# Kernel optimization log

Measured on AMD Instinct MI355X. Metric: run time of the kernel, lower is better.

## Reference

```python
"""Hybrid diffusion / flow-matching backbone layer over latent tokens with a context prefix.

Each trunk layer has two pre-norm residual sub-layers, both adaLN-modulated (shift, scale, gate
from SiLU(cond) through a per-layer linear map):
  1. parallel token mixers on one combined input projection:
       - bidirectional HGRN2 gated linear recurrence (state expansion, per-layer forget lower bound,
         chunkwise form); each latent scan starts from its direction's final context state
       - FNet Fourier mixing: real part of the 2-D DFT over (positions, group channels), 4 groups
     each branch projected to D_MODEL, merged by per-channel sigmoid gates, then one output projection
  2. PEER product-key retrieval of single-neuron experts.
Context tokens use the same weights, are modulated by c_ctx and only read context tokens.
A final RMSNorm is applied to the latent stream.

Inputs : x (BATCH, SEQ, D_MODEL), c (BATCH, D_MODEL), ctx (BATCH, CTX_LEN, D_MODEL), c_ctx (D_MODEL,)
         plus per-layer parameters (see setup_inputs).
Output : latent stream (BATCH, SEQ, D_MODEL).
"""
import jax, jax.numpy as jnp
from jax import lax

D_MODEL = 1024
BATCH = 8
SEQ = 4096
DEPTH = 1

CTX_LEN = 256
EPS = 1e-6
HG_HEADS = 4
HG_DK = 128
HG_DV = 128
HG_WIDTH = HG_HEADS * HG_DK
CHUNK = 64
FT_GROUPS = 4
FT_GROUP_W = 128
FT_WIDTH = FT_GROUPS * FT_GROUP_W
IN_COLS = 5 * HG_WIDTH + FT_WIDTH + 2 * D_MODEL
SPLIT_POINTS = (HG_WIDTH, 2 * HG_WIDTH, 3 * HG_WIDTH, 4 * HG_WIDTH, 5 * HG_WIDTH,
                5 * HG_WIDTH + FT_WIDTH, 5 * HG_WIDTH + FT_WIDTH + D_MODEL)
PEER_HEADS = 8
PEER_NKEYS = 128
PEER_EXPERTS = PEER_NKEYS * PEER_NKEYS
PEER_DKEY = 256
PEER_TOPK = 16
PEER_TOKEN_BLOCK = 128


def _rmsnorm(x, g):
    x32 = x.astype(jnp.float32)
    y = x32 * lax.rsqrt(jnp.mean(x32 * x32, axis=-1, keepdims=True) + EPS)
    return y.astype(x.dtype) * g


def _modulate(x, g, shift, scale):
    return _rmsnorm(x, g) * (1.0 + scale) + shift


def _heads(t, n_heads):
    b, l, _ = t.shape
    return t.reshape(b, l, n_heads, -1).transpose(0, 2, 1, 3)


def _flip(t):
    return jnp.flip(t, axis=2)


def _forget(z, lb):
    return lb + (1.0 - lb) * jax.nn.sigmoid(_heads(z, HG_HEADS).astype(jnp.float32))


def _hgrn2_scan(q, f, v, s0):
    """HGRN2 recurrence S_t = diag(f_t) S_{t-1} + (1 - f_t) i_t^T, o_t = S_t^T q_t, chunkwise.
    q, f: (B, H, L, DK); v: (B, H, L, DV); s0: (B, H, DK, DV). Returns o (B,H,L,DV) f32, final state."""
    b_, h_, l_, dk = q.shape
    n = l_ // CHUNK
    f32 = jnp.float32
    rs = lambda t: t.reshape(b_, h_, n, CHUNK, t.shape[-1])
    q32 = rs(q.astype(f32) * (dk ** -0.5))
    logf = rs(jnp.log(f))
    k = rs(1.0 - f)
    v32 = rs(v.astype(f32))
    b = jnp.cumsum(logf, axis=3)
    b_mid = b[:, :, :, CHUNK // 2 - 1:CHUNK // 2, :]
    b_last = b[:, :, :, -1:, :]
    a = jnp.einsum('bhnik,bhnjk->bhnij', q32 * jnp.exp(b - b_mid), k * jnp.exp(b_mid - b))
    mask = jnp.tril(jnp.ones((CHUNK, CHUNK), dtype=bool))
    a = jnp.where(mask, a, 0.0)
    o_intra = jnp.einsum('bhnij,bhnjv->bhniv', a, v32)
    q_dec = q32 * jnp.exp(b)
    k_dec = k * jnp.exp(b_last - b)
    decay = jnp.exp(b_last[:, :, :, 0, :])

    def step(s, xs):
        qd, kd, vc, dc = xs
        o = jnp.einsum('bhck,bhkv->bhcv', qd, s)
        s = dc[..., None] * s + jnp.einsum('bhck,bhcv->bhkv', kd, vc)
        return s, o

    xs = (jnp.moveaxis(q_dec, 2, 0), jnp.moveaxis(k_dec, 2, 0),
          jnp.moveaxis(v32, 2, 0), jnp.moveaxis(decay, 2, 0))
    s_final, o_inter = lax.scan(step, s0.astype(f32), xs)
    o = o_intra + jnp.moveaxis(o_inter, 0, 2)
    return o.reshape(b_, h_, l_, -1), s_final


def _hgrn2_final_state(f, v):
    """Final HGRN2 state of a scan from zero state: sum_s diag(prod_{r>s} f_r)(1 - f_s) v_s^T."""
    b = jnp.cumsum(jnp.log(f), axis=2)
    k_dec = (1.0 - f) * jnp.exp(b[:, :, -1:, :] - b)
    return jnp.einsum('bhlk,bhlv->bhkv', k_dec, v.astype(jnp.float32))


def _fourier(t):
    """Real part of the 2-D DFT over (positions, group channels) for each channel group."""
    b_, l_, _ = t.shape
    t32 = t.astype(jnp.float32).reshape(b_, l_, FT_GROUPS, FT_GROUP_W)
    y = jnp.fft.fftn(t32, axes=(1, 3), norm='ortho').real
    return y.reshape(b_, l_, FT_WIDTH).astype(t.dtype)


def _merge(o_hg, zg, zft, zgh, zgf, hg_norm_g, w_hg_out, w_ft_out, w_out):
    """Branch outputs -> D_MODEL each, per-channel sigmoid gates, single output projection."""
    dt = zg.dtype
    o = o_hg * lax.rsqrt(jnp.mean(o_hg * o_hg, axis=-1, keepdims=True) + EPS) * hg_norm_g[:, None, :]
    b_, h_, l_, dv = o.shape
    o = o.transpose(0, 2, 1, 3).reshape(b_, l_, h_ * dv).astype(dt) * jax.nn.silu(zg)
    y_hg = o @ w_hg_out
    y_ft = _fourier(zft) @ w_ft_out
    y = jax.nn.sigmoid(zgh) * y_hg + jax.nn.sigmoid(zgf) * y_ft
    return y @ w_out


def _peer(u, w_q, sub_keys, u_tab, v_tab):
    """PEER: 8 heads, product keys (2 x 128 sub-keys), top-16 per half, top-16 of 256, softmax."""
    b_, l_, d = u.shape
    xt = u.reshape(-1, PEER_TOKEN_BLOCK, d)

    def block(xb):
        t = xb.shape[0]
        q = (xb @ w_q).reshape(t, PEER_HEADS, 2, PEER_DKEY // 2)
        s = jnp.einsum('thpk,hpnk->thpn', q, sub_keys).astype(jnp.float32)
        sv, si = lax.top_k(s, PEER_TOPK)
        cand = sv[:, :, 0, :, None] + sv[:, :, 1, None, :]
        cidx = si[:, :, 0, :, None] * PEER_NKEYS + si[:, :, 1, None, :]
        cv, ci = lax.top_k(cand.reshape(t, PEER_HEADS, PEER_TOPK * PEER_TOPK), PEER_TOPK)
        eidx = jnp.take_along_axis(cidx.reshape(t, PEER_HEADS, PEER_TOPK * PEER_TOPK), ci, axis=-1)
        gates = jax.nn.softmax(cv, axis=-1)
        ue = jnp.take(u_tab, eidx, axis=0)
        act = jax.nn.gelu(jnp.einsum('thkd,td->thk', ue, xb), approximate=False)
        ve = jnp.take(v_tab, eidx, axis=0)
        w = (gates * act.astype(jnp.float32)).astype(v_tab.dtype)
        return jnp.einsum('thk,thkd->td', w, ve)

    return lax.map(block, xt).reshape(b_, l_, d)


def setup_inputs(seed: int = 0) -> dict:
    key = jax.random.key(seed)
    ks = jax.random.split(key, 20)
    nrm = lambda k, shape, s: jax.random.normal(k, shape, jnp.float32) * s
    return {
        "x": nrm(ks[0], (BATCH, SEQ, D_MODEL), 1.0),
        "c": nrm(ks[1], (BATCH, D_MODEL), 1.0),
        "ctx": nrm(ks[2], (BATCH, CTX_LEN, D_MODEL), 1.0),
        "c_ctx": nrm(ks[3], (D_MODEL,), 1.0),
        "w_ada": nrm(ks[4], (DEPTH, D_MODEL, 6 * D_MODEL), 0.5 * D_MODEL ** -0.5),
        "b_ada": nrm(ks[5], (DEPTH, 6 * D_MODEL), 0.02),
        "norm_mix_g": 1.0 + nrm(ks[6], (DEPTH, D_MODEL), 0.02),
        "norm_ffn_g": 1.0 + nrm(ks[7], (DEPTH, D_MODEL), 0.02),
        "w_in": nrm(ks[8], (DEPTH, D_MODEL, IN_COLS), D_MODEL ** -0.5),
        "hg_lb_f": nrm(ks[9], (DEPTH + 1, HG_WIDTH), 0.1),
        "hg_lb_b": nrm(ks[10], (DEPTH + 1, HG_WIDTH), 0.1),
        "hg_norm_g": 1.0 + nrm(ks[11], (DEPTH, HG_HEADS, HG_DV), 0.02),
        "w_hg_out": nrm(ks[12], (DEPTH, HG_WIDTH, D_MODEL), HG_WIDTH ** -0.5),
        "w_ft_out": nrm(ks[13], (DEPTH, FT_WIDTH, D_MODEL), FT_WIDTH ** -0.5),
        "w_out": nrm(ks[14], (DEPTH, D_MODEL, D_MODEL), D_MODEL ** -0.5),
        "peer_w_q": nrm(ks[15], (DEPTH, D_MODEL, PEER_HEADS * PEER_DKEY), D_MODEL ** -0.5),
        "peer_sub_keys": nrm(ks[16], (DEPTH, PEER_HEADS, 2, PEER_NKEYS, PEER_DKEY // 2), (PEER_DKEY // 2) ** -0.5),
        "peer_u": nrm(ks[17], (DEPTH, PEER_EXPERTS, D_MODEL), D_MODEL ** -0.5),
        "peer_v": nrm(ks[18], (DEPTH, PEER_EXPERTS, D_MODEL), PEER_HEADS ** -0.5),
        "final_norm_g": 1.0 + nrm(ks[19], (D_MODEL,), 0.02),
    }


def reference(x, c, ctx, c_ctx, w_ada, b_ada, norm_mix_g, norm_ffn_g, w_in, hg_lb_f, hg_lb_b,
              hg_norm_g, w_hg_out, w_ft_out, w_out, peer_w_q, peer_sub_keys, peer_u, peer_v,
              final_norm_g):
    lb_f_all = jnp.cumsum(jax.nn.softmax(hg_lb_f.astype(jnp.float32), axis=0), axis=0)
    lb_b_all = jnp.cumsum(jax.nn.softmax(hg_lb_b.astype(jnp.float32), axis=0), axis=0)
    h, hc = x, ctx
    for l in range(DEPTH):
        lb_f = lb_f_all[l].reshape(HG_HEADS, 1, HG_DK)
        lb_b = lb_b_all[l].reshape(HG_HEADS, 1, HG_DK)
        mod = jax.nn.silu(c) @ w_ada[l] + b_ada[l]
        sh1, sc1, g1, sh2, sc2, g2 = jnp.split(mod[:, None, :], 6, axis=-1)
        modc = jax.nn.silu(c_ctx) @ w_ada[l] + b_ada[l]
        sh1c, sc1c, g1c, sh2c, sc2c, g2c = jnp.split(modc, 6)

        uc = _modulate(hc, norm_mix_g[l], sh1c, sc1c)
        if l < DEPTH - 1:
            qc, ffc, fbc, ic, gc, ftc, ghc, gfc = jnp.split(uc @ w_in[l], SPLIT_POINTS, axis=-1)
            ffc, fbc = _forget(ffc, lb_f), _forget(fbc, lb_b)
            vc, qch = _heads(ic, HG_HEADS), _heads(qc, HG_HEADS)
            zeros = jnp.zeros((hc.shape[0], HG_HEADS, HG_DK, HG_DV), jnp.float32)
            oc_f, s_f = _hgrn2_scan(qch, ffc, vc, zeros)
            oc_b, s_b = _hgrn2_scan(_flip(qch), _flip(fbc), _flip(vc), zeros)
            hc = hc + g1c * _merge(oc_f + _flip(oc_b), gc, ftc, ghc, gfc,
                                   hg_norm_g[l], w_hg_out[l], w_ft_out[l], w_out[l])
            hc = hc + g2c * _peer(_modulate(hc, norm_ffn_g[l], sh2c, sc2c),
                                  peer_w_q[l], peer_sub_keys[l], peer_u[l], peer_v[l])
        else:
            ffc, fbc, ic = jnp.split(uc @ w_in[l][:, HG_WIDTH:4 * HG_WIDTH], 3, axis=-1)
            vc = _heads(ic, HG_HEADS)
            s_f = _hgrn2_final_state(_forget(ffc, lb_f), vc)
            s_b = _hgrn2_final_state(_flip(_forget(fbc, lb_b)), _flip(vc))

        u = _modulate(h, norm_mix_g[l], sh1, sc1)
        q, ff, fb, i, g, ft, gh, gf = jnp.split(u @ w_in[l], SPLIT_POINTS, axis=-1)
        qh, vh = _heads(q, HG_HEADS), _heads(i, HG_HEADS)
        o_f, _ = _hgrn2_scan(qh, _forget(ff, lb_f), vh, s_f)
        o_b, _ = _hgrn2_scan(_flip(qh), _flip(_forget(fb, lb_b)), _flip(vh), s_b)
        h = h + g1 * _merge(o_f + _flip(o_b), g, ft, gh, gf,
                            hg_norm_g[l], w_hg_out[l], w_ft_out[l], w_out[l])
        h = h + g2 * _peer(_modulate(h, norm_ffn_g[l], sh2, sc2),
                           peer_w_q[l], peer_sub_keys[l], peer_u[l], peer_v[l])
    return _rmsnorm(h, final_norm_g)
```

## Files before the change

### kernel.hip

```cpp
#include <hip/hip_runtime.h>
#include <hip/hip_cooperative_groups.h>
#include <cstdio>
#include <cstdint>
namespace cg = cooperative_groups;
#define LAS __attribute__((address_space(3)))
namespace pg8 {
#define PG8_LAS __attribute__((address_space(3)))
typedef _Float16 f16x8 __attribute__((ext_vector_type(8)));
typedef float f32x4 __attribute__((ext_vector_type(4)));
typedef unsigned u32x4 __attribute__((ext_vector_type(4)));
typedef unsigned u32x2 __attribute__((ext_vector_type(2)));
constexpr int BM = 256, BK = 64, HALF = 128, HTB = HALF * BK * 2, STAGE_BYTES = 8 * HTB, NXCD = 8, WGM = 8;

__host__ __device__ __forceinline__ int lds_byte(int r, int c) { const int st = (r >> 4) * 2 + (c >> 5), rr = r & 15, cc = c & 31, ob = rr * 64 + cc * 2; return st * 1024 + (ob ^ (((ob >> 9) & 1) << 5)); }
__host__ __device__ __forceinline__ void stage_rc(int b, int& R, int& C) { const int st = b / 1024, sb = b % 1024, swz = sb ^ (((sb >> 9) & 1) << 5); R = (st >> 1) * 16 + swz / 64; C = (st & 1) * 32 + (swz % 64) / 2; }
__host__ __device__ __forceinline__ int perm32(int rho) { const int n = rho >> 4, i = rho & 15; return 8 * (i >> 2) + 4 * n + (i & 3); }

struct Unit { int pm, pn; };
struct Gemm { const void* A; const void* Bt; int lda, ldb, K; };

struct TileOrder {
    int nM, nN, nwg, G, c, rep;
    __device__ void init(int nM_, int nN_, int G_, int c_, int rep_ = 1) { nM = nM_; nN = nN_; nwg = nM * nN; G = G_; c = c_; rep = rep_; }
    __device__ bool map(long L, Unit& u) const {
// ... 151 lines not shown
        if (nloc == 0u) { xcd_barrier_complete(bar, b.x, nloc, nx); b.st[0] = nloc; b.st[1] = nx; }
        const unsigned old = xb_add(&bar[XB_XSUB(b.x)], 1u);
        const unsigned gen = old / nloc;
        if (old + 1u == (gen + 1u) * nloc) {
            __builtin_amdgcn_fence(__ATOMIC_RELEASE, "agent");
            asm volatile("s_waitcnt vmcnt(0)" ::: "memory");
            const unsigned og = xb_add(&bar[XB_TOP], 1u);
            const unsigned tg = og / nx;
            if (og + 1u == (tg + 1u) * nx) xb_add(&bar[XB_TOPGEN], 1u);
            else XB_SPIN(xb_ld(&bar[XB_TOPGEN]) == tg, bar);
            __builtin_amdgcn_fence(__ATOMIC_ACQUIRE, "agent");
            xb_add(&bar[XB_XGEN(b.x)], 1u);
            asm volatile("s_waitcnt vmcnt(0)" ::: "memory");
        } else {
            XB_SPIN(xb_ld(&bar[XB_XGEN(b.x)]) == gen, bar);
            __builtin_amdgcn_fence(__ATOMIC_ACQUIRE, "agent");
            asm volatile("s_waitcnt vmcnt(0)" ::: "memory");
        }
    }
    __syncthreads();
}

typedef _Float16 h16;
typedef h16 h16x2 __attribute__((ext_vector_type(2)));
typedef h16 h16x4 __attribute__((ext_vector_type(4)));
typedef h16 h16x8 __attribute__((ext_vector_type(8)));
typedef float f32x4 __attribute__((ext_vector_type(4)));
typedef float f32x2 __attribute__((ext_vector_type(2)));
typedef unsigned u32x4 __attribute__((ext_vector_type(4)));
typedef unsigned u32x2 __attribute__((ext_vector_type(2)));

constexpr int D = 1024, NB = 8, SEQ = 4096, T = NB * SEQ, LC = 256, TC = NB * LC, TALL = T + TC;
constexpr int NTHREADS = 512;
constexpr int LDS_BYTES = 136 * 1024;
constexpr float EPS = 1e-6f;
constexpr size_t MiB = (size_t)1 << 20;
constexpr size_t OFF_CTL = 0;
constexpr size_t OFF_MOD = 64 * 1024;
constexpr size_t OFF_LB = 320 * 1024;
constexpr size_t OFF_WA = 1 * MiB;
constexpr size_t OFF_WG = 6 * MiB;
constexpr size_t OFF_WF = 10 * MiB;
constexpr size_t OFF_WHG = 12 * MiB;
constexpr size_t OFF_WFT = 13 * MiB;
constexpr size_t OFF_WOUT = 14 * MiB;
constexpr size_t OFF_WS = 16 * MiB;
constexpr size_t OFF_UALL = 20 * MiB;
constexpr size_t OFF_OF = 88 * MiB;
constexpr size_t OFF_OB = 120 * MiB;
constexpr size_t OFF_FTT = 152 * MiB;
constexpr size_t OFF_Q = 216 * MiB;
constexpr size_t OFF_LF = 248 * MiB;
constexpr size_t OFF_LBK = 282 * MiB;
constexpr size_t OFF_V = 316 * MiB;
constexpr size_t OFF_G = 350 * MiB;
constexpr size_t OFF_Y1 = 382 * MiB;
constexpr size_t OFF_DFT256 = 512 * 1024;
constexpr size_t OFF_YFT = 446 * MiB;
constexpr size_t OFF_USTATE = 446 * MiB;
constexpr size_t OFF_DLOG = 460 * MiB;
constexpr size_t WS_NEED = 510 * MiB;
constexpr size_t OFF_GH = 216 * MiB;
constexpr size_t OFF_GF = 280 * MiB;
constexpr size_t OFF_Y = 152 * MiB;
constexpr size_t OFF_U2 = 20 * MiB;
constexpr size_t OFF_TU = 478 * MiB;
constexpr size_t OFF_TV = 494 * MiB;
constexpr size_t OFF_QX = 120 * MiB;
constexpr size_t OFF_SU = 768 * 1024;
constexpr size_t OFF_SV = 832 * 1024;
constexpr size_t OFF_SX = 205 * MiB;
constexpr size_t OFF_SC = 216 * MiB;
constexpr size_t OFF_EIDX = 152 * MiB;
constexpr size_t OFF_GATE = 168 * MiB;
constexpr size_t OFF_W = 184 * MiB;
constexpr size_t OFF_PSS = 200 * MiB;
constexpr size_t OFF_PACT = 216 * MiB;
constexpr size_t OFF_H2 = 216 * MiB;
constexpr int CTL_RANK = 4096;
constexpr size_t CTL_ZERO_BYTES = 32 * 1024;

struct Params { const float* in[20]; float* out; unsigned char* ws; int ph_lo, ph_hi; };

__device__ __forceinline__ unsigned pk2(float a, float b) { h16x2 v = {(h16)a, (h16)b}; return __builtin_bit_cast(unsigned, v); }
__device__ __forceinline__ float wave_sum(float v) {
#pragma unroll
    for (int o = 32; o >= 1; o >>= 1) v += __shfl_xor(v, o);
    return v; }
__device__ __forceinline__ float sigmoidf_(float z) { return 1.0f / (1.0f + __expf(-z)); }

constexpr int N_MOD = 192, N_LB = 1, N_TRA = 640, N_TRG = 512, N_TRHG = 128, N_TRFT = 128, N_TROUT = 256, N_WF = 128, N_WSF = 256, N_DFT = 1;
constexpr int P0_TOTAL = N_MOD + N_LB + N_TRA + N_TRG + N_TRHG + N_TRFT + N_TROUT + N_WF + N_WSF + N_DFT;

__device__ __forceinline__ void p0_mod(const Params& p, LAS float* sm, int idx) {
    const int tid = threadIdx.x;
    for (int i = tid; i < 9 * 1024; i += NTHREADS) { const int r = i >> 10, k = i & 1023; const float c = (r < 8) ? p.in[1][r * 1024 + k] : p.in[3][k]; sm[i] = c / (1.0f + __expf(-c)); }
    __syncthreads();
    const int col = tid & 31, ks = tid >> 5;
    float acc[9];
#pragma unroll
    for (int r = 0; r < 9; ++r) acc[r] = 0.f;
    const float* w = p.in[4] + (size_t)(ks * 64) * 6144 + idx * 32 + col;
#pragma unroll 8
    for (int k = 0; k < 64; ++k) { const float wv = w[(size_t)k * 6144];
#pragma unroll
        for (int r = 0; r < 9; ++r) acc[r] += sm[r * 1024 + ks * 64 + k] * wv; }
    LAS float* red = sm + 9 * 1024;
#pragma unroll
    for (int r = 0; r < 9; ++r) red[(ks * 9 + r) * 32 + col] = acc[r];
    __syncthreads();
    float* mod = (float*)(p.ws + OFF_MOD);
// ... 498 lines not shown
}

__device__ __forceinline__ void a1_prepass(const Params& p) {
    const int wave = threadIdx.x >> 6, lane = threadIdx.x & 63;
    const h16* OF = (const h16*)(p.ws + OFF_OF); const h16* OB = (const h16*)(p.ws + OFF_OB); h16* G = (h16*)(p.ws + OFF_G);
    const float* hgn = p.in[11];
    for (int t = blockIdx.x * 8 + wave; t < T; t += gridDim.x * 8) {
        const size_t off = (size_t)t * 512 + lane * 8;
        const h16x8 a = *(const h16x8*)(OF + off), bq = *(const h16x8*)(OB + off), g = *(const h16x8*)(G + off);
        float o[8]; float ss = 0.f;
#pragma unroll
        for (int j = 0; j < 8; ++j) { o[j] = (float)a[j] + (float)bq[j]; ss += o[j] * o[j]; }
        ss += __shfl_xor(ss, 1); ss += __shfl_xor(ss, 2); ss += __shfl_xor(ss, 4); ss += __shfl_xor(ss, 8);
        const float rstd = rsqrtf(ss * (1.0f / 128.0f) + EPS);
        float r[8];
#pragma unroll
        for (int j = 0; j < 8; ++j) r[j] = o[j] * rstd * hgn[lane * 8 + j] * (float)g[j];
        u32x4 w; w.x = pk2(r[0], r[1]); w.y = pk2(r[2], r[3]); w.z = pk2(r[4], r[5]); w.w = pk2(r[6], r[7]);
        *(u32x4*)(G + off) = w;
    }
}

__device__ __forceinline__ void convert_tables(const Params& p) {
    const int wave = threadIdx.x >> 6, lane = threadIdx.x & 63;
    for (int r2 = blockIdx.x * 8 + wave; r2 < 2 * 16384; r2 += gridDim.x * 8) {
        const int tb = r2 >> 14, e = r2 & 16383;
        const float* src = (tb ? p.in[18] : p.in[17]) + (size_t)e * D + lane * 16;
        f32x4 v[4]; float amax = 0.f;
#pragma unroll
        for (int j = 0; j < 4; ++j) { v[j] = *(const f32x4*)(src + 4 * j); amax = fmaxf(amax, fmaxf(fmaxf(fabsf(v[j].x), fabsf(v[j].y)), fmaxf(fabsf(v[j].z), fabsf(v[j].w)))); }
#pragma unroll
        for (int o = 32; o >= 1; o >>= 1) amax = fmaxf(amax, __shfl_xor(amax, o));
        const float qs = amax > 0.f ? amax * (1.0f / 127.0f) : 1.0f, inv = 1.0f / qs;
        const int bias = tb ? 128 : 0;
        u32x4 w;
#pragma unroll
        for (int j = 0; j < 4; ++j) { const int q0 = (int)rintf(v[j].x * inv) + bias, q1 = (int)rintf(v[j].y * inv) + bias, q2 = (int)rintf(v[j].z * inv) + bias, q3 = (int)rintf(v[j].w * inv) + bias;
            w[j] = (unsigned)(q0 & 255) | ((unsigned)(q1 & 255) << 8) | ((unsigned)(q2 & 255) << 16) | ((unsigned)(q3 & 255) << 24); }
        unsigned char* dst = p.ws + (tb ? OFF_TV : OFF_TU);
        *(u32x4*)(dst + ((size_t)(lane >> 3) * 16384 + e) * 128 + (lane & 7) * 16) = w;
        if (lane == 0) ((float*)(p.ws + (tb ? OFF_SV : OFF_SU)))[e] = qs;
    }
}

__device__ __forceinline__ unsigned f2key(float x) { const unsigned b = __builtin_bit_cast(unsigned, x); return b ^ ((b >> 31) ? 0xFFFFFFFFu : 0x80000000u); }
__device__ __forceinline__ float key2f(unsigned u) { const unsigned b = (u & 0x80000000u) ? (u ^ 0x80000000u) : ~u; return __builtin_bit_cast(float, b); }
__device__ __forceinline__ unsigned umax3(unsigned a, unsigned b, unsigned c) { return max(max(a, b), c); }
#define CE_DESC(a, b) do { const unsigned hi_ = max(a, b), lo_ = min(a, b); a = hi_; b = lo_; } while (0)
template <int N> __device__ __forceinline__ void sort16_desc(unsigned (&k)[N], const int base) {
#pragma unroll
    for (int size = 2; size <= 16; size *= 2)
#pragma unroll
        for (int stride = size / 2; stride > 0; stride /= 2)
#pragma unroll
            for (int i = 0; i < 16; ++i) { const int j = i ^ stride;
                if (j > i) { if ((i & size) == 0 || size == 16) CE_DESC(k[base + i], k[base + j]); else CE_DESC(k[base + j], k[base + i]); } }
}
template <int N> __device__ __forceinline__ void merge16_desc(unsigned (&k)[N], const int a, const int b) {
#pragma unroll
    for (int i = 0; i < 16; ++i) k[a + i] = max(k[a + i], k[b + 15 - i]);
#pragma unroll
    for (int stride = 8; stride > 0; stride /= 2)
#pragma unroll
        for (int i = 0; i < 16; ++i) if ((i & stride) == 0) CE_DESC(k[a + i], k[a + i + stride]);
}
__device__ __forceinline__ void top16_of_128(const float* sc, unsigned (&out)[16]) {
    unsigned s[128];
// ... 85 lines not shown
    const float keep = up ? pj[2 * j + 1] : pj[2 * j], send = up ? pj[2 * j] : pj[2 * j + 1]; pj[j] = keep + __shfl_xor(send, (MASK)); }
    RED_STEP(16, 1) RED_STEP(8, 2) RED_STEP(4, 4)
#undef RED_STEP
    if (tk.ok) { float* po = PACT + ((size_t)s * T + tk.t) * 128 + 16 * g + c; po[0] = pj[0]; po[8] = pj[1]; }
}
__device__ __forceinline__ void peer_u_phase(const Params& p, const XcdInfo xi) {
    const int wave = threadIdx.x >> 6, lane = threadIdx.x & 63, g = lane >> 3, c = lane & 7;
    const unsigned char* QX = (const unsigned char*)(p.ws + OFF_QX); const unsigned char* TU = (const unsigned char*)(p.ws + OFF_TU);
    const int* EIDX = (const int*)(p.ws + OFF_EIDX); float* PACT = (float*)(p.ws + OFF_PACT);
    const int t0 = xi.rank * 8 + wave, step = xi.nloc * 8, ntok = (T - t0 + step - 1) / step;
    for (int s = xi.px; s < 8; s += xi.npop) {
        const unsigned char* tus = TU + (size_t)s * 16384 * 128 + 16 * c; const unsigned char* qxs = QX + s * 128 + 16 * c;
        int eN[16]; u32x4 rA[16], rB[16]; u32x4 xA, xB;
        { PeerTok k0 = peer_tok(0, t0, step); peer_ld_e(EIDX, k0.t, g, eN); xA = *(const u32x4*)(qxs + (size_t)k0.t * D); peer_ld_rows(tus, eN, rA);
          PeerTok k1 = peer_tok(1, t0, step); peer_ld_e(EIDX, k1.t, g, eN); }
        for (int i = 0; i < ntok; i += 2) {
            { const PeerTok k1 = peer_tok(i + 1, t0, step), k2 = peer_tok(i + 2, t0, step);
              PEER_TOUCH(rA[15]);
              xB = *(const u32x4*)(qxs + (size_t)k1.t * D); peer_ld_rows(tus, eN, rB); peer_ld_e(EIDX, k2.t, g, eN);
              __builtin_amdgcn_sched_barrier(0);
              peer_u_compute(rA, xA, PACT, s, peer_tok(i, t0, step), lane, g, c);
              __builtin_amdgcn_sched_barrier(0); }
            { const PeerTok k2 = peer_tok(i + 2, t0, step), k3 = peer_tok(i + 3, t0, step);
              PEER_TOUCH(rB[15]);
              xA = *(const u32x4*)(qxs + (size_t)k2.t * D); peer_ld_rows(tus, eN, rA); peer_ld_e(EIDX, k3.t, g, eN);
              __builtin_amdgcn_sched_barrier(0);
              PeerTok k1 = peer_tok(i + 1, t0, step); k1.ok = k1.ok && (i + 1 < ntok);
              peer_u_compute(rB, xB, PACT, s, k1, lane, g, c);
              __builtin_amdgcn_sched_barrier(0); }
        }
    }
}
__device__ __forceinline__ void peer_combine(const Params& p) {
    const float* PACT = (const float*)(p.ws + OFF_PACT); const float* GATE = (const float*)(p.ws + OFF_GATE); h16* WH = (h16*)(p.ws + OFF_W);
    const int* EIDX = (const int*)(p.ws + OFF_EIDX); const float* SU = (const float*)(p.ws + OFF_SU); const float* SV = (const float*)(p.ws + OFF_SV); const float* SX = (const float*)(p.ws + OFF_SX);
    for (size_t i = (size_t)blockIdx.x * NTHREADS + threadIdx.x; i < (size_t)T * 128 / 4; i += (size_t)gridDim.x * NTHREADS) {
        f32x4 a = *(const f32x4*)(PACT + i * 4);
#pragma unroll
        for (int s = 1; s < 8; ++s) a += *(const f32x4*)(PACT + (size_t)s * T * 128 + i * 4);
        const f32x4 gt = *(const f32x4*)(GATE + i * 4); const int4 e4 = *(const int4*)(EIDX + i * 4);
        const int ee[4] = {e4.x, e4.y, e4.z, e4.w};
        const float sx = SX[i >> 5];
        float w[4];
#pragma unroll
        for (int j = 0; j < 4; ++j) { const float act = a[j] * sx * SU[ee[j]]; w[j] = gt[j] * (0.5f * act * (1.0f + erff(act * 0.70710678118654752f))) * SV[ee[j]] * 64.0f; }
        *(u32x2*)(WH + i * 4) = (u32x2){pk2(w[0], w[1]), pk2(w[2], w[3])}; }
}
__device__ __forceinline__ void peer_v_compute(const u32x4 (&r)[16], const u32x4 wlo, const u32x4 whi, const f32x2 hv, const f32x2 gv, float* H2, float* PSS, int s, PeerTok tk, int lane, int g, int c) {
    float acc[16];
#pragma unroll
    for (int i = 0; i < 16; ++i) acc[i] = 0.f;
    float wsum = 0.f;
#pragma unroll
    for (int jp = 0; jp < 8; ++jp) {
        const unsigned wpair = jp < 4 ? wlo[jp] : whi[jp - 4]; const h16x2 w2 = __builtin_bit_cast(h16x2, wpair);
        wsum += (float)w2[0] + (float)w2[1];
#pragma unroll
        for (int d = 0; d < 4; ++d) { const unsigned a = r[2 * jp][d], bq = r[2 * jp + 1][d];
            acc[4 * d + 0] = __builtin_amdgcn_fdot2(__builtin_bit_cast(h16x2, __builtin_amdgcn_perm(bq, a, 0x0C040C00u)), w2, acc[4 * d + 0], false);
            acc[4 * d + 1] = __builtin_amdgcn_fdot2(__builtin_bit_cast(h16x2, __builtin_amdgcn_perm(bq, a, 0x0C050C01u)), w2, acc[4 * d + 1], false);
            acc[4 * d + 2] = __builtin_amdgcn_fdot2(__builtin_bit_cast(h16x2, __builtin_amdgcn_perm(bq, a, 0x0C060C02u)), w2, acc[4 * d + 2], false);
            acc[4 * d + 3] = __builtin_amdgcn_fdot2(__builtin_bit_cast(h16x2, __builtin_amdgcn_perm(bq, a, 0x0C070C03u)), w2, acc[4 * d + 3], false); }
    }
    const float corr = wsum * (128.0f / 16777216.0f);
#pragma unroll
    for (int i = 0; i < 16; ++i) acc[i] -= corr;
#define RED_STEP(NIN, MASK) _Pragma("unroll") for (int j = 0; j < (NIN) / 2; ++j) { const bool up = (lane & (MASK)) != 0; \
    const float keep = up ? acc[2 * j + 1] : acc[2 * j], send = up ? acc[2 * j] : acc[2 * j + 1]; acc[j] = keep + __shfl_xor(send, (MASK)); }
    RED_STEP(16, 8) RED_STEP(8, 16) RED_STEP(4, 32)
#undef RED_STEP
    float ss = 0.f;
#pragma unroll
    for (int j = 0; j < 2; ++j) { const int col = s * 128 + 16 * c + 8 * j + g;
        const float h2 = hv[j] + gv[j] * (acc[j] * (16777216.0f / 64.0f));
        if (tk.ok) H2[(size_t)tk.t * D + col] = h2;
        ss += h2 * h2; }
    ss = wave_sum(ss);
    if (lane == 0 && tk.ok) PSS[(size_t)s * T + tk.t] = ss;
}
__device__ __forceinline__ void peer_v_phase(const Params& p, const XcdInfo xi) {
    const int wave = threadIdx.x >> 6, lane = threadIdx.x & 63, g = lane >> 3, c = lane & 7;
    const unsigned char* TV = (const unsigned char*)(p.ws + OFF_TV); const int* EIDX = (const int*)(p.ws + OFF_EIDX); const h16* WH = (const h16*)(p.ws + OFF_W);
    const float* mod = (const float*)(p.ws + OFF_MOD); const float* H = p.out; float* H2 = (float*)(p.ws + OFF_H2); float* PSS = (float*)(p.ws + OFF_PSS);
    const int t0 = xi.rank * 8 + wave, step = xi.nloc * 8, ntok = (T - t0 + step - 1) / step;
    for (int s = xi.px; s < 8; s += xi.npop) {
        const unsigned char* tvs = TV + (size_t)s * 16384 * 128 + 16 * c;
        const int colb = s * 128 + 16 * c + g;
        int eN[16]; u32x4 rA[16], rB[16]; u32x4 wA0, wA1, wB0, wB1; f32x2 hA, hB, gA, gB;
#define V_LD_SIDE(W0, W1, HV, GV, tt) do { W0 = *(const u32x4*)(WH + (size_t)(tt) * 128 + 16 * g); W1 = *(const u32x4*)(WH + (size_t)(tt) * 128 + 16 * g + 8); \
        HV = (f32x2){H[(size_t)(tt) * D + colb], H[(size_t)(tt) * D + colb + 8]}; GV = (f32x2){mod[((tt) >> 12) * 6144 + 5120 + colb], mod[((tt) >> 12) * 6144 + 5120 + colb + 8]}; } while (0)
        { PeerTok k0 = peer_tok(0, t0, step); peer_ld_e(EIDX, k0.t, g, eN); V_LD_SIDE(wA0, wA1, hA, gA, k0.t); peer_ld_rows(tvs, eN, rA);
          PeerTok k1 = peer_tok(1, t0, step); peer_ld_e(EIDX, k1.t, g, eN); }
        for (int i = 0; i < ntok; i += 2) {
            { const PeerTok k1 = peer_tok(i + 1, t0, step), k2 = peer_tok(i + 2, t0, step);
              PEER_TOUCH(rA[15]);
              V_LD_SIDE(wB0, wB1, hB, gB, k1.t); peer_ld_rows(tvs, eN, rB); peer_ld_e(EIDX, k2.t, g, eN);
              __builtin_amdgcn_sched_barrier(0);
              peer_v_compute(rA, wA0, wA1, hA, gA, H2, PSS, s, peer_tok(i, t0, step), lane, g, c);
              __builtin_amdgcn_sched_barrier(0); }
            { const PeerTok k2 = peer_tok(i + 2, t0, step), k3 = peer_tok(i + 3, t0, step);
              PEER_TOUCH(rB[15]);
              V_LD_SIDE(wA0, wA1, hA, gA, k2.t); peer_ld_rows(tvs, eN, rA); peer_ld_e(EIDX, k3.t, g, eN);
              __builtin_amdgcn_sched_barrier(0);
              PeerTok k1 = peer_tok(i + 1, t0, step); k1.ok = k1.ok && (i + 1 < ntok);
              peer_v_compute(rB, wB0, wB1, hB, gB, H2, PSS, s, k1, lane, g, c);
              __builtin_amdgcn_sched_barrier(0); }
        }
#undef V_LD_SIDE
    }
}
__device__ __forceinline__ void peer_final(const Params& p) {
    const int wave = threadIdx.x >> 6, lane = threadIdx.x & 63;
    const float* PSS = (const float*)(p.ws + OFF_PSS); float* OUT = p.out; const float* H2 = (const float*)(p.ws + OFF_H2); const float* fg = p.in[19];
    for (int t = blockIdx.x * 8 + wave; t < T; t += gridDim.x * 8) {
        float ss = (lane < 8) ? PSS[(size_t)lane * T + t] : 0.f;
        ss = wave_sum(ss);
        const float rstd = rsqrtf(ss * (1.0f / D) + EPS);
#pragma unroll
        for (int j = 0; j < 4; ++j) { const int cc = j * 256 + lane * 4; const f32x4 hv = *(const f32x4*)(H2 + (size_t)t * D + cc), fv = *(const f32x4*)(fg + cc);
            *(f32x4*)(OUT + (size_t)t * D + cc) = hv * rstd * fv; }
    }
}
#ifndef REP_A
#define REP_A 1
#endif
#ifndef REP_FT
#define REP_FT 1
#endif
#ifndef REP_DFT
#define REP_DFT 1
#endif
#ifndef REP_GATE
#define REP_GATE 1
#endif
constexpr int N_PHASES = 15;
#ifndef MK_CGSYNC
#define MK_CGSYNC 0
#endif
__device__ __forceinline__ Params load_params(volatile LAS unsigned* pw) {
    Params q;
    unsigned long long v[22];
#pragma unroll
    for (int i = 0; i < 22; ++i) { const unsigned lo = (unsigned)__builtin_amdgcn_readfirstlane((int)pw[2 * i]), hi = (unsigned)__builtin_amdgcn_readfirstlane((int)pw[2 * i + 1]); v[i] = ((unsigned long long)hi << 32) | lo; }
#pragma unroll
    for (int i = 0; i < 20; ++i) q.in[i] = (const float*)v[i];
    q.out = (float*)v[20]; q.ws = (unsigned char*)v[21];
    q.ph_lo = __builtin_amdgcn_readfirstlane((int)pw[44]); q.ph_hi = __builtin_amdgcn_readfirstlane((int)pw[45]);
    return q;
}
__global__ void __launch_bounds__(NTHREADS, 2) mega(Params pk) {
    extern __shared__ __attribute__((aligned(16))) unsigned char smem[];
    LAS unsigned char* lds = (LAS unsigned char*)smem;
    const int G = gridDim.x, c = blockIdx.x;
// ... 35 lines not shown
        { pg8::Gemm g{ws + OFF_UALL, ws + OFF_WF, 1024, 1024, 1024}; pg8::TileOrder S; S.init(128, 4, G, c, REP_FT); EpiFT E{ws}; pg8::gemm_phase(lds, g, S, E); }
    PHASE_END(2)
    PHASE_BEGIN(3) for (int it = blockIdx.x; it < 192; it += gridDim.x) hgrn_mfma_unit<false>(p, lds, it / 3, it % 3);
        fft1_phase(p, lds, (int)((blockIdx.x + 64u) % gridDim.x), gridDim.x); convert_tables(p); PHASE_END(3)
    PHASE_BEGIN(4) for (int it = blockIdx.x; it < 256; it += gridDim.x) hgrn_mfma_unit<true>(p, lds, it >> 2, it & 3); PHASE_END(4)
    PHASE_BEGIN(5)
        { pg8::Gemm g{ws + OFF_DFT256, ws + OFF_Y1, 512, 512, 512}; pg8::TileOrder S; S.init(1, 256, G, c, REP_DFT); EpiDFT E{ws}; pg8::gemm_phase(lds, g, S, E); }
        { pg8::Gemm g{ws + OFF_UALL, ws + OFF_WG, 1024, 1024, 1024}; pg8::TileOrder S; S.init(128, 8, G, c, REP_GATE); EpiGate E{ws}; pg8::gemm_phase(lds, g, S, E); }
        a1_prepass(p);
    PHASE_END(5)
    PHASE_BEGIN(6)
        { pg8::Gemm g{ws + OFF_G, ws + OFF_WHG, 512, 512, 512}; pg8::TileOrder S; S.init(128, 4, G, c); EpiMerge1<false> E{ws}; pg8::gemm_phase(lds, g, S, E); }
        { pg8::Gemm g{ws + OFF_YFT, ws + OFF_WFT, 512, 512, 512}; pg8::TileOrder S; S.init(128, 4, G, c); EpiMerge1<true> E{ws}; pg8::gemm_phase(lds, g, S, E); }
    PHASE_END(6)
    PHASE_BEGIN(7)
        pg8::Gemm g{ws + OFF_Y, ws + OFF_WOUT, 1024, 1024, 1024}; pg8::TileOrder S; S.init(128, 4, G, c);
        EpiMerge2 E{p.in[0], p.out, (const float*)(ws + OFF_MOD)}; pg8::gemm_phase(lds, g, S, E);
    PHASE_END(7)
    PHASE_BEGIN(8) modulate_rows(p.out, (h16*)(ws + OFF_U2), T, p.in[7], (const float*)(ws + OFF_MOD), 3072, 4096, 0, (signed char*)(ws + OFF_QX), (float*)(ws + OFF_SX)); PHASE_END(8)
    PHASE_BEGIN(9)
        pg8::Gemm g{ws + OFF_U2, ws + OFF_WS, 1024, 1024, 1024}; pg8::TileOrder S; S.init(128, 8, G, c);
        EpiF32 E{(float*)(ws + OFF_SC), 2048}; pg8::gemm_phase(lds, g, S, E);
    PHASE_END(9)
    PHASE_BEGIN(10) topk_phase(p, lds); PHASE_END(10)
    XcdInfo xi;
    if (fused) {
        unsigned cnt[8]; int npop = 0, px = 0;
#pragma unroll
        for (int j = 0; j < 8; ++j) { cnt[j] = xb_ld(&ctl[CTL_RANK + 64 * j]); if (j < (int)(bar.x & 7u)) px += (cnt[j] > 0u); npop += (cnt[j] > 0u); }
        xi.px = px; xi.npop = npop > 0 ? npop : 1; xi.rank = (int)misc[2]; xi.nloc = (int)cnt[bar.x & 7u]; if (xi.nloc < 1) xi.nloc = 1;
    } else { xi.px = c & 7; xi.npop = 8; xi.rank = c >> 3; xi.nloc = G >> 3; }
    PHASE_BEGIN(11) peer_u_phase(p, xi); PHASE_END(11)
    PHASE_BEGIN(12) peer_combine(p); PHASE_END(12)
    PHASE_BEGIN(13) peer_v_phase(p, xi); PHASE_END(13)
    PHASE_BEGIN(14) peer_final(p); }
#undef IN
#undef SEAM
#undef PHASE_BEGIN
#undef PHASE_END
}

#ifndef MK_SINGLE
#define MK_SINGLE 1
#endif
extern "C" void kernel_launch(void* const* d_in, const int* in_sizes, int n_in, void* d_out, int out_size, void* d_ws, size_t ws_size, hipStream_t stream) {
    static int grid = 0;
    if (grid == 0) {
        if (n_in != 20 || out_size != T * D || ws_size < WS_NEED) { fprintf(stderr, "kernel_launch: unexpected shapes (n_in %d out %d ws %zu)\n", n_in, out_size, ws_size); grid = -1; return; }
        int dev = 0, cus = 0, per_cu = 0;
        hipGetDevice(&dev); hipDeviceGetAttribute(&cus, hipDeviceAttributeMultiprocessorCount, dev);
        if (hipFuncSetAttribute((const void*)mega, hipFuncAttributeMaxDynamicSharedMemorySize, LDS_BYTES) != hipSuccess) { fprintf(stderr, "kernel_launch: hipFuncSetAttribute failed\n"); grid = -1; return; }
        hipOccupancyMaxActiveBlocksPerMultiprocessor(&per_cu, (const void*)mega, NTHREADS, LDS_BYTES);
        if (per_cu < 1) { fprintf(stderr, "kernel_launch: occupancy query says %d blocks per CU\n", per_cu); grid = -1; return; }
        grid = cus;
    }
    if (grid < 0) return;
    if (hipMemsetAsync((char*)d_ws + OFF_CTL, 0, CTL_ZERO_BYTES, stream) != hipSuccess) { fprintf(stderr, "kernel_launch: memset failed\n"); return; }
    Params p{};
    for (int i = 0; i < 20; ++i) p.in[i] = (const float*)d_in[i];
    p.out = (float*)d_out; p.ws = (unsigned char*)d_ws;
#if MK_SINGLE
    p.ph_lo = 0; p.ph_hi = N_PHASES;
    void* args[] = {&p};
    hipError_t e = hipLaunchCooperativeKernel((const void*)mega, dim3(grid), dim3(NTHREADS), args, LDS_BYTES, stream);
    if (e != hipSuccess) fprintf(stderr, "cooperative launch failed: %s (grid %d)\n", hipGetErrorString(e), grid);
#else
    for (int ph = 0; ph < N_PHASES; ++ph) { p.ph_lo = ph; p.ph_hi = ph + 1; hipLaunchKernelGGL(mega, dim3(grid), dim3(NTHREADS), LDS_BYTES, stream, p); }
// ... 3 lines not shown
```

Measured before the change: 2.383 ms.

## Move PEER value gather to int8 MFMA with LDS-staged expert rows

Rewrites the PEER value phase so that expert value rows are gathered into a per-wave LDS ring via global_load_lds and reduced with int8 16x16x64 MFMA using transposed LDS reads. The previous approach used fdot2 on packed half pairs. The combine phase now quantises per-token weights into a hi/lo int8 pair with a per-token scale and packs expert indices into a side record, which is prefetched into LDS three deep. The residual add and the sum of squares move into the final RMSNorm phase. This adds LDS usage (136 to 156 KiB), a signed value-table encoding and extra quantisation error in the weights, in exchange for matrix-core throughput and overlapped gathers.

```diff
diff --git a/kernel.hip b/kernel.hip
--- a/kernel.hip
+++ b/kernel.hip
@@ -207,7 +207,7 @@
 
 constexpr int D = 1024, NB = 8, SEQ = 4096, T = NB * SEQ, LC = 256, TC = NB * LC, TALL = T + TC;
 constexpr int NTHREADS = 512;
-constexpr int LDS_BYTES = 136 * 1024;
+constexpr int LDS_BYTES = 156 * 1024;
 constexpr float EPS = 1e-6f;
 constexpr size_t MiB = (size_t)1 << 20;
 constexpr size_t OFF_CTL = 0;
@@ -251,7 +251,8 @@
 constexpr size_t OFF_W = 184 * MiB;
 constexpr size_t OFF_PSS = 200 * MiB;
 constexpr size_t OFF_PACT = 216 * MiB;
-constexpr size_t OFF_H2 = 216 * MiB;
+constexpr size_t OFF_PO = 216 * MiB;
+constexpr size_t OFF_SIDE = 88 * MiB;
 constexpr int CTL_RANK = 4096;
 constexpr size_t CTL_ZERO_BYTES = 32 * 1024;
 
@@ -816,7 +817,7 @@
 #pragma unroll
         for (int o = 32; o >= 1; o >>= 1) amax = fmaxf(amax, __shfl_xor(amax, o));
         const float qs = amax > 0.f ? amax * (1.0f / 127.0f) : 1.0f, inv = 1.0f / qs;
-        const int bias = tb ? 128 : 0;
+        const int bias = 0;
         u32x4 w;
 #pragma unroll
         for (int j = 0; j < 4; ++j) { const int q0 = (int)rintf(v[j].x * inv) + bias, q1 = (int)rintf(v[j].y * inv) + bias, q2 = (int)rintf(v[j].z * inv) + bias, q3 = (int)rintf(v[j].w * inv) + bias;
@@ -968,93 +969,117 @@
     }
 }
 __device__ __forceinline__ void peer_combine(const Params& p) {
-    const float* PACT = (const float*)(p.ws + OFF_PACT); const float* GATE = (const float*)(p.ws + OFF_GATE); h16* WH = (h16*)(p.ws + OFF_W);
+    const int wave = threadIdx.x >> 6, lane = threadIdx.x & 63;
+    const float* PACT = (const float*)(p.ws + OFF_PACT); const float* GATE = (const float*)(p.ws + OFF_GATE); unsigned char* SIDE = p.ws + OFF_SIDE;
     const int* EIDX = (const int*)(p.ws + OFF_EIDX); const float* SU = (const float*)(p.ws + OFF_SU); const float* SV = (const float*)(p.ws + OFF_SV); const float* SX = (const float*)(p.ws + OFF_SX);
-    for (size_t i = (size_t)blockIdx.x * NTHREADS + threadIdx.x; i < (size_t)T * 128 / 4; i += (size_t)gridDim.x * NTHREADS) {
-        f32x4 a = *(const f32x4*)(PACT + i * 4);
-#pragma unroll
-        for (int s = 1; s < 8; ++s) a += *(const f32x4*)(PACT + (size_t)s * T * 128 + i * 4);
-        const f32x4 gt = *(const f32x4*)(GATE + i * 4); const int4 e4 = *(const int4*)(EIDX + i * 4);
-        const int ee[4] = {e4.x, e4.y, e4.z, e4.w};
-        const float sx = SX[i >> 5];
-        float w[4];
-#pragma unroll
-        for (int j = 0; j < 4; ++j) { const float act = a[j] * sx * SU[ee[j]]; w[j] = gt[j] * (0.5f * act * (1.0f + erff(act * 0.70710678118654752f))) * SV[ee[j]] * 64.0f; }
-        *(u32x2*)(WH + i * 4) = (u32x2){pk2(w[0], w[1]), pk2(w[2], w[3])}; }
-}
-__device__ __forceinline__ void peer_v_compute(const u32x4 (&r)[16], const u32x4 wlo, const u32x4 whi, const f32x2 hv, const f32x2 gv, float* H2, float* PSS, int s, PeerTok tk, int lane, int g, int c) {
-    float acc[16];
-#pragma unroll
-    for (int i = 0; i < 16; ++i) acc[i] = 0.f;
-    float wsum = 0.f;
-#pragma unroll
-    for (int jp = 0; jp < 8; ++jp) {
-        const unsigned wpair = jp < 4 ? wlo[jp] : whi[jp - 4]; const h16x2 w2 = __builtin_bit_cast(h16x2, wpair);
-        wsum += (float)w2[0] + (float)w2[1];
-#pragma unroll
-        for (int d = 0; d < 4; ++d) { const unsigned a = r[2 * jp][d], bq = r[2 * jp + 1][d];
-            acc[4 * d + 0] = __builtin_amdgcn_fdot2(__builtin_bit_cast(h16x2, __builtin_amdgcn_perm(bq, a, 0x0C040C00u)), w2, acc[4 * d + 0], false);
-            acc[4 * d + 1] = __builtin_amdgcn_fdot2(__builtin_bit_cast(h16x2, __builtin_amdgcn_perm(bq, a, 0x0C050C01u)), w2, acc[4 * d + 1], false);
-            acc[4 * d + 2] = __builtin_amdgcn_fdot2(__builtin_bit_cast(h16x2, __builtin_amdgcn_perm(bq, a, 0x0C060C02u)), w2, acc[4 * d + 2], false);
-            acc[4 * d + 3] = __builtin_amdgcn_fdot2(__builtin_bit_cast(h16x2, __builtin_amdgcn_perm(bq, a, 0x0C070C03u)), w2, acc[4 * d + 3], false); }
-    }
-    const float corr = wsum * (128.0f / 16777216.0f);
-#pragma unroll
-    for (int i = 0; i < 16; ++i) acc[i] -= corr;
-#define RED_STEP(NIN, MASK) _Pragma("unroll") for (int j = 0; j < (NIN) / 2; ++j) { const bool up = (lane & (MASK)) != 0; \
-    const float keep = up ? acc[2 * j + 1] : acc[2 * j], send = up ? acc[2 * j] : acc[2 * j + 1]; acc[j] = keep + __shfl_xor(send, (MASK)); }
-    RED_STEP(16, 8) RED_STEP(8, 16) RED_STEP(4, 32)
-#undef RED_STEP
-    float ss = 0.f;
-#pragma unroll
-    for (int j = 0; j < 2; ++j) { const int col = s * 128 + 16 * c + 8 * j + g;
-        const float h2 = hv[j] + gv[j] * (acc[j] * (16777216.0f / 64.0f));
-        if (tk.ok) H2[(size_t)tk.t * D + col] = h2;
-        ss += h2 * h2; }
-    ss = wave_sum(ss);
-    if (lane == 0 && tk.ok) PSS[(size_t)s * T + tk.t] = ss;
-}
-__device__ __forceinline__ void peer_v_phase(const Params& p, const XcdInfo xi) {
-    const int wave = threadIdx.x >> 6, lane = threadIdx.x & 63, g = lane >> 3, c = lane & 7;
-    const unsigned char* TV = (const unsigned char*)(p.ws + OFF_TV); const int* EIDX = (const int*)(p.ws + OFF_EIDX); const h16* WH = (const h16*)(p.ws + OFF_W);
-    const float* mod = (const float*)(p.ws + OFF_MOD); const float* H = p.out; float* H2 = (float*)(p.ws + OFF_H2); float* PSS = (float*)(p.ws + OFF_PSS);
+    for (int t = blockIdx.x * 8 + wave; t < T; t += gridDim.x * 8) {
+        const float sx = SX[t]; float w[2]; int e[2]; float amax = 0.f;
+#pragma unroll
+        for (int j = 0; j < 2; ++j) { const int k = lane + 64 * j; float a = 0.f;
+#pragma unroll
+            for (int s = 0; s < 8; ++s) a += PACT[((size_t)s * T + t) * 128 + k];
+            e[j] = EIDX[(size_t)t * 128 + k];
+            const float act = a * sx * SU[e[j]];
+            w[j] = GATE[(size_t)t * 128 + k] * (0.5f * act * (1.0f + erff(act * 0.70710678118654752f))) * SV[e[j]];
+            amax = fmaxf(amax, fabsf(w[j])); }
+#pragma unroll
+        for (int o = 32; o >= 1; o >>= 1) amax = fmaxf(amax, __shfl_xor(amax, o));
+        const float inv = amax > 0.f ? 16256.0f / amax : 0.f;
+        unsigned char* rec = SIDE + (size_t)t * 1024;
+#pragma unroll
+        for (int j = 0; j < 2; ++j) { const int k = lane + 64 * j; const int W = (int)rintf(w[j] * inv); const int hi = W >> 7, lo = W & 127;
+            const int y = k >> 4, ks = (k >> 3) & 1, h = (k >> 2) & 1, gk = k & 3, off = 512 + ks * 128 + gk * 16 + 8 * h + y;
+            ((int*)rec)[k] = e[j]; rec[off] = (unsigned char)(hi & 255); rec[off + 64] = (unsigned char)lo; }
+        if (lane == 0) *(float*)(rec + 768) = amax * (1.0f / 16256.0f);
+    }
+}
+typedef int i32x4 __attribute__((ext_vector_type(4)));
+__device__ __forceinline__ unsigned lds_addr(const volatile LAS void* p) { return (unsigned)(size_t)p; }
+__device__ __forceinline__ void glds16_asm(const void* gsrc, unsigned lds_dst) {
+    unsigned keep;
+    asm volatile("s_mov_b32 %0, m0\n\ts_mov_b32 m0, %2\n\ts_nop 0\n\tglobal_load_lds_dwordx4 %1, off\n\ts_mov_b32 m0, %0" : "=&s"(keep) : "v"(gsrc), "s"(lds_dst) : "memory");
+}
+#define PV_WAIT_VM(n) asm volatile("s_waitcnt vmcnt(" #n ")" ::: "memory")
+__device__ __forceinline__ void pv_fill(const unsigned char* tvs, LAS unsigned char* lds, unsigned side_slot, unsigned ring_buf, const int ks, int lane) {
+    const int g = lane >> 3;
+    const u32x4 i0 = *(LAS u32x4*)(lds + side_slot + (16 * g + 8 * ks) * 4), i1 = *(LAS u32x4*)(lds + side_slot + (16 * g + 8 * ks + 4) * 4);
+    const unsigned ids[8] = {i0.x, i0.y, i0.z, i0.w, i1.x, i1.y, i1.z, i1.w};
+#pragma unroll
+    for (int m = 0; m < 8; ++m) glds16_asm(tvs + (size_t)ids[m] * 128 + ((((lane & 7) ^ g ^ (m & 1))) << 4), ring_buf + m * 1024);
+}
+__device__ __forceinline__ void pv_kstep(LAS unsigned char* lds, unsigned ring_buf, const i32x4 afrag, i32x4 (&acc)[8], int lane) {
+    const int gk = lane >> 4, q = (lane & 15) >> 1, pp = lane & 1;
+    const unsigned base0 = ring_buf + (8 * gk + q) * 128 + 8 * pp;
+    const int xr = q ^ (gk & 1);
+#pragma unroll
+    for (int ng = 0; ng < 2; ++ng) {
+        u32x2 r[8];
+#pragma unroll
+        for (int j = 0; j < 4; ++j) { const int n = 4 * ng + j;
+#pragma unroll
+            for (int h = 0; h < 2; ++h) { const unsigned a = base0 + h * 4096 + (((unsigned)(n ^ xr)) << 4);
+                asm volatile("ds_read_b64_tr_b8 %0, %1" : "=v"(r[2 * j + h]) : "v"(a) : "memory"); } }
+        asm volatile("s_waitcnt lgkmcnt(0)" : "+v"(r[0]), "+v"(r[1]), "+v"(r[2]), "+v"(r[3]), "+v"(r[4]), "+v"(r[5]), "+v"(r[6]), "+v"(r[7]) :: "memory");
+        __builtin_amdgcn_sched_barrier(0);
+#pragma unroll
+        for (int j = 0; j < 4; ++j) { const i32x4 bf = (i32x4){(int)r[2 * j].x, (int)r[2 * j].y, (int)r[2 * j + 1].x, (int)r[2 * j + 1].y};
+            acc[4 * ng + j] = __builtin_amdgcn_mfma_i32_16x16x64_i8(afrag, bf, acc[4 * ng + j], 0, 0, 0); }
+    }
+}
+__device__ __forceinline__ void peer_v_phase(const Params& p, LAS unsigned char* lds, const XcdInfo xi) {
+    const int wave = __builtin_amdgcn_readfirstlane(threadIdx.x >> 6), lane = threadIdx.x & 63;
+    const unsigned char* TV = p.ws + OFF_TV; const unsigned char* SIDE = p.ws + OFF_SIDE; float* PO = (float*)(p.ws + OFF_PO);
     const int t0 = xi.rank * 8 + wave, step = xi.nloc * 8, ntok = (T - t0 + step - 1) / step;
+    const unsigned ring = __builtin_amdgcn_readfirstlane(lds_addr(lds + wave * 16384)), side = __builtin_amdgcn_readfirstlane(lds_addr(lds + 131072 + wave * 3072));
+    LAS unsigned char* l0 = (LAS unsigned char*)0;
     for (int s = xi.px; s < 8; s += xi.npop) {
-        const unsigned char* tvs = TV + (size_t)s * 16384 * 128 + 16 * c;
-        const int colb = s * 128 + 16 * c + g;
-        int eN[16]; u32x4 rA[16], rB[16]; u32x4 wA0, wA1, wB0, wB1; f32x2 hA, hB, gA, gB;
-#define V_LD_SIDE(W0, W1, HV, GV, tt) do { W0 = *(const u32x4*)(WH + (size_t)(tt) * 128 + 16 * g); W1 = *(const u32x4*)(WH + (size_t)(tt) * 128 + 16 * g + 8); \
-        HV = (f32x2){H[(size_t)(tt) * D + colb], H[(size_t)(tt) * D + colb + 8]}; GV = (f32x2){mod[((tt) >> 12) * 6144 + 5120 + colb], mod[((tt) >> 12) * 6144 + 5120 + colb + 8]}; } while (0)
-        { PeerTok k0 = peer_tok(0, t0, step); peer_ld_e(EIDX, k0.t, g, eN); V_LD_SIDE(wA0, wA1, hA, gA, k0.t); peer_ld_rows(tvs, eN, rA);
-          PeerTok k1 = peer_tok(1, t0, step); peer_ld_e(EIDX, k1.t, g, eN); }
-        for (int i = 0; i < ntok; i += 2) {
-            { const PeerTok k1 = peer_tok(i + 1, t0, step), k2 = peer_tok(i + 2, t0, step);
-              PEER_TOUCH(rA[15]);
-              V_LD_SIDE(wB0, wB1, hB, gB, k1.t); peer_ld_rows(tvs, eN, rB); peer_ld_e(EIDX, k2.t, g, eN);
-              __builtin_amdgcn_sched_barrier(0);
-              peer_v_compute(rA, wA0, wA1, hA, gA, H2, PSS, s, peer_tok(i, t0, step), lane, g, c);
-              __builtin_amdgcn_sched_barrier(0); }
-            { const PeerTok k2 = peer_tok(i + 2, t0, step), k3 = peer_tok(i + 3, t0, step);
-              PEER_TOUCH(rB[15]);
-              V_LD_SIDE(wA0, wA1, hA, gA, k2.t); peer_ld_rows(tvs, eN, rA); peer_ld_e(EIDX, k3.t, g, eN);
-              __builtin_amdgcn_sched_barrier(0);
-              PeerTok k1 = peer_tok(i + 1, t0, step); k1.ok = k1.ok && (i + 1 < ntok);
-              peer_v_compute(rB, wB0, wB1, hB, gB, H2, PSS, s, k1, lane, g, c);
-              __builtin_amdgcn_sched_barrier(0); }
-        }
-#undef V_LD_SIDE
+        const unsigned char* tvs = TV + (size_t)s * 16384 * 128;
+        glds16_asm(SIDE + (size_t)peer_tok(0, t0, step).t * 1024 + lane * 16, side);
+        glds16_asm(SIDE + (size_t)peer_tok(1, t0, step).t * 1024 + lane * 16, side + 1024);
+        PV_WAIT_VM(0);
+        pv_fill(tvs, l0, side, ring, 0, lane); pv_fill(tvs, l0, side, ring + 8192, 1, lane);
+        for (int i = 0; i < ntok; ++i) {
+            const unsigned sl_cur = side + (unsigned)(i % 3) * 1024, sl_nxt = side + (unsigned)((i + 1) % 3) * 1024, sl_nn = side + (unsigned)((i + 2) % 3) * 1024;
+            i32x4 acc[8];
+#pragma unroll
+            for (int n = 0; n < 8; ++n) acc[n] = (i32x4){0, 0, 0, 0};
+            if (i == 0) PV_WAIT_VM(8); else PV_WAIT_VM(16);
+            const int fi = lane & 15;
+            const i32x4 z4 = (i32x4){0, 0, 0, 0};
+            i32x4 af = *(LAS i32x4*)(l0 + sl_cur + 512 + (fi < 2 ? fi : 0) * 64 + (lane >> 4) * 16); af = fi < 2 ? af : z4;
+            pv_kstep(l0, ring, af, acc, lane);
+            glds16_asm(SIDE + (size_t)peer_tok(i + 2, t0, step).t * 1024 + lane * 16, sl_nn);
+            pv_fill(tvs, l0, sl_nxt, ring, 0, lane);
+            PV_WAIT_VM(9);
+            af = *(LAS i32x4*)(l0 + sl_cur + 512 + 128 + (fi < 2 ? fi : 0) * 64 + (lane >> 4) * 16); af = fi < 2 ? af : z4;
+            pv_kstep(l0, ring + 8192, af, acc, lane);
+            const float sw = *(LAS float*)(l0 + sl_cur + 768);
+            const PeerTok tk = peer_tok(i, t0, step);
+            float* po = PO + (size_t)(tk.ok ? tk.t : T) * D + s * 128 + (lane & 15);
+            if (lane < 16) {
+#pragma unroll
+                for (int n = 0; n < 8; ++n) { const float v = (float)(128 * acc[n][0] + acc[n][1]) * sw;
+                    asm volatile("global_store_dword %0, %1, off" :: "v"(po + 16 * n), "v"(v) : "memory"); }
+            }
+            pv_fill(tvs, l0, sl_nxt, ring + 8192, 1, lane);
+        }
+        PV_WAIT_VM(0);
     }
 }
 __device__ __forceinline__ void peer_final(const Params& p) {
     const int wave = threadIdx.x >> 6, lane = threadIdx.x & 63;
-    const float* PSS = (const float*)(p.ws + OFF_PSS); float* OUT = p.out; const float* H2 = (const float*)(p.ws + OFF_H2); const float* fg = p.in[19];
+    float* OUT = p.out; const float* PO = (const float*)(p.ws + OFF_PO); const float* mod = (const float*)(p.ws + OFF_MOD); const float* fg = p.in[19];
     for (int t = blockIdx.x * 8 + wave; t < T; t += gridDim.x * 8) {
-        float ss = (lane < 8) ? PSS[(size_t)lane * T + t] : 0.f;
+        f32x4 h2[4]; float ss = 0.f;
+#pragma unroll
+        for (int j = 0; j < 4; ++j) { const int cc = j * 256 + lane * 4;
+            const f32x4 hv = *(const f32x4*)(OUT + (size_t)t * D + cc), pv = *(const f32x4*)(PO + (size_t)t * D + cc), gv = *(const f32x4*)(mod + (t >> 12) * 6144 + 5120 + cc);
+            h2[j] = hv + gv * pv; ss += h2[j].x * h2[j].x + h2[j].y * h2[j].y + h2[j].z * h2[j].z + h2[j].w * h2[j].w; }
         ss = wave_sum(ss);
         const float rstd = rsqrtf(ss * (1.0f / D) + EPS);
 #pragma unroll
-        for (int j = 0; j < 4; ++j) { const int cc = j * 256 + lane * 4; const f32x4 hv = *(const f32x4*)(H2 + (size_t)t * D + cc), fv = *(const f32x4*)(fg + cc);
-            *(f32x4*)(OUT + (size_t)t * D + cc) = hv * rstd * fv; }
+        for (int j = 0; j < 4; ++j) { const int cc = j * 256 + lane * 4; const f32x4 fv = *(const f32x4*)(fg + cc);
+            *(f32x4*)(OUT + (size_t)t * D + cc) = h2[j] * rstd * fv; }
     }
 }
 #ifndef REP_A
@@ -1156,7 +1181,7 @@
     } else { xi.px = c & 7; xi.npop = 8; xi.rank = c >> 3; xi.nloc = G >> 3; }
     PHASE_BEGIN(11) peer_u_phase(p, xi); PHASE_END(11)
     PHASE_BEGIN(12) peer_combine(p); PHASE_END(12)
-    PHASE_BEGIN(13) peer_v_phase(p, xi); PHASE_END(13)
+    PHASE_BEGIN(13) peer_v_phase(p, lds, xi); PHASE_END(13)
     PHASE_BEGIN(14) peer_final(p); }
 #undef IN
 #undef SEAM
```

Measured after the change: 2.182 ms. -8.5%, faster.
